# Kernel optimization log

Measured on AMD Instinct MI355X. Metric: run time of the kernel, lower is better.

The kernel has to match this reference:

```python
import functools
import jax, jax.numpy as jnp
from jax import lax

D_MODEL = 1024
BATCH = 8
SEQ = 2048
DEPTH = 1
DEC_BATCH = 128
DEC_SEQ = 4
PAST_LEN = 8192
PAGE_SIZE = 128

RET_HEADS = 4
RET_DK = 128
RET_DV = 256
RET_CHUNK = 128
MLA_HEADS = 8
MLA_Q_LORA = 384
MLA_KV_LORA = 256
MLA_D_NOPE = 128
MLA_D_ROPE = 64
MLA_D_V = 128
MLA_Q_BLOCK = 128
N_MEM = 256
X_HEADS = 4
X_HD = 64
N_BRANCH = 3
D_FF = -(-8 * D_MODEL // (3 * 256)) * 256
ROPE_BASE = 10000.0
RMS_EPS = 1e-6
IN_SIZES = (RET_HEADS * RET_DK, RET_HEADS * RET_DK, RET_HEADS * RET_DV, RET_HEADS * RET_DV,
            MLA_Q_LORA, MLA_KV_LORA, MLA_D_ROPE, X_HEADS * X_HD, N_BRANCH * D_MODEL)
D_IN = (2 * RET_HEADS * RET_DK + 2 * RET_HEADS * RET_DV + MLA_Q_LORA + MLA_KV_LORA
        + MLA_D_ROPE + X_HEADS * X_HD + N_BRANCH * D_MODEL)


def rms_norm(x, g):
    xf = x.astype(jnp.float32)
    y = xf * lax.rsqrt(jnp.mean(xf * xf, axis=-1, keepdims=True) + RMS_EPS)
    return (y * g.astype(jnp.float32)).astype(x.dtype)


def rope(x, pos):
    half = x.shape[-1] // 2
    inv = ROPE_BASE ** (-jnp.arange(half, dtype=jnp.float32) / half)
    ang = pos.astype(jnp.float32)[:, None] * inv[None, :]
    cos, sin = jnp.cos(ang)[:, None, :], jnp.sin(ang)[:, None, :]
    xf = x.astype(jnp.float32)
    x1, x2 = xf[..., :half], xf[..., half:]
    return jnp.concatenate([x1 * cos - x2 * sin, x1 * sin + x2 * cos], axis=-1).astype(x.dtype)


def split_cols(z):
    out, off = [], 0
    for n in IN_SIZES:
        out.append(z[..., off:off + n])
        off += n
    return out


def ret_log_gamma():
    return jnp.log1p(-jnp.exp2(-5.0 - jnp.arange(RET_HEADS, dtype=jnp.float32)))


def retention_chunk(q, k, v, s):
    L = q.shape[2]
    lg = ret_log_gamma()
    i = jnp.arange(L, dtype=jnp.float32)
    diff = i[:, None] - i[None, :]
    decay = jnp.where(diff[None] >= 0, jnp.exp(jnp.maximum(diff, 0.0)[None] * lg[:, None, None]), 0.0)
    q_dec = jnp.exp((i[None, :] + 1.0) * lg[:, None])
    k_dec = jnp.exp((L - 1.0 - i[None, :]) * lg[:, None])
    inner = jnp.einsum('bhid,bhjd->bhij', q, k) * decay
    o = (jnp.einsum('bhij,bhje->bhie', inner, v)
         + jnp.einsum('bhid,bhde->bhie', q * q_dec[None, :, :, None], s))
    s_new = (s * jnp.exp(L * lg)[None, :, None, None]
             + jnp.einsum('bhjd,bhje->bhde', k * k_dec[None, :, :, None], v))
    return o, s_new


def retention_prompt(q, k, v):
    b, S = q.shape[:2]
    nc = S // RET_CHUNK

    def to_chunks(t):
        return t.reshape(b, nc, RET_CHUNK, RET_HEADS, t.shape[-1]).transpose(1, 0, 3, 2, 4)

    def step(s, xs):
        qc, kc, vc = xs
        o, s = retention_chunk(qc, kc, vc, s)
        return s, o

    s0 = jnp.zeros((b, RET_HEADS, RET_DK, RET_DV), jnp.float32)
    s_fin, o = lax.scan(step, s0, (to_chunks(q), to_chunks(k), to_chunks(v)))
    o = o.transpose(1, 0, 3, 2, 4).reshape(b, S, RET_HEADS, RET_DV)
    return o, s_fin


def retention_sample(q, k, v, s0):
    tr = lambda t: t.transpose(0, 2, 1, 3)
    o, s = retention_chunk(tr(q), tr(k), tr(v), s0)
    return tr(o), s


def mla_prompt_attend(q_lat, q_pe, ckv, kpe):
    b, S = q_lat.shape[:2]
    nb = S // MLA_Q_BLOCK
    scale = (MLA_D_NOPE + MLA_D_ROPE) ** -0.5
    kpos = jnp.arange(S)

    def blk(xs):
        ql, qp, start = xs
        s = jnp.einsum('bqhl,bkl->bhqk', ql, ckv) + jnp.einsum('bqhr,bkr->bhqk', qp, kpe)
        qpos = start + jnp.arange(MLA_Q_BLOCK)
        mask = kpos[None, :] <= qpos[:, None]
        s = jnp.where(mask, s.astype(jnp.float32) * scale, -jnp.inf)
        p = jax.nn.softmax(s, axis=-1).astype(ckv.dtype)
        return jnp.einsum('bhqk,bkl->bqhl', p, ckv)

    def to_blocks(t):
        return t.reshape(b, nb, MLA_Q_BLOCK, *t.shape[2:]).swapaxes(0, 1)

    o = lax.map(blk, (to_blocks(q_lat), to_blocks(q_pe), jnp.arange(nb) * MLA_Q_BLOCK))
    return o.swapaxes(0, 1).reshape(b, S, MLA_HEADS, MLA_KV_LORA)


def mla_sample_attend(q_lat, q_pe, ckv_new, kpe_new, ckv_past, kpe_past):
    T = q_lat.shape[1]
    P = ckv_past.shape[1]
    scale = (MLA_D_NOPE + MLA_D_ROPE) ** -0.5
    s_past = (jnp.einsum('bqhl,bkl->bhqk', q_lat, ckv_past)
              + jnp.einsum('bqhr,bkr->bhqk', q_pe, kpe_past)).astype(jnp.float32) * scale
    s_new = (jnp.einsum('bqhl,bkl->bhqk', q_lat, ckv_new)
             + jnp.einsum('bqhr,bkr->bhqk', q_pe, kpe_new)).astype(jnp.float32) * scale
    causal = jnp.arange(T)[None, :] <= jnp.arange(T)[:, None]
    s_new = jnp.where(causal, s_new, -jnp.inf)
    p = jax.nn.softmax(jnp.concatenate([s_past, s_new], axis=-1), axis=-1)
    p_past = p[..., :P].astype(ckv_past.dtype)
    p_new = p[..., P:].astype(ckv_new.dtype)
    return (jnp.einsum('bhqk,bkl->bqhl', p_past, ckv_past)
            + jnp.einsum('bhqk,bkl->bqhl', p_new, ckv_new))


def mem_kv(mem, p):
    b, m, _ = mem.shape
    mn = rms_norm(mem, p['norm_mem'])
    k = (mn @ p['w_mem_k']).reshape(b, m, X_HEADS, X_HD)
    v = (mn @ p['w_mem_v']).reshape(b, m, X_HEADS, X_HD)
    return k, v


def mem_attend(q, mk, mv):
    s = jnp.einsum('bshd,bmhd->bhsm', q, mk).astype(jnp.float32) * (X_HD ** -0.5)
    p = jax.nn.softmax(s, axis=-1).astype(mv.dtype)
    return jnp.einsum('bhsm,bmhd->bshd', p, mv)


def decoder_layer(x, pos, mem_k, mem_v, p, ret_fn, mla_fn):
    b, s, _ = x.shape
    u = rms_norm(x, p['norm_mix_pre'])
    rq, rk, rv, rg, cq, ckv, kpe, xq, gates = split_cols(u @ p['w_in'])

    rq = rope(rq.reshape(b, s, RET_HEADS, RET_DK), pos).astype(jnp.float32)
    rk = rope(rk.reshape(b, s, RET_HEADS, RET_DK), pos).astype(jnp.float32) * (RET_DK ** -0.5)
    rv = rv.reshape(b, s, RET_HEADS, RET_DV).astype(jnp.float32)
    o_ret, ret_state = ret_fn(rq, rk, rv)
    o_ret = o_ret * lax.rsqrt(jnp.mean(o_ret * o_ret, axis=-1, keepdims=True) + RMS_EPS)
    o_ret = (jax.nn.silu(rg.astype(jnp.float32)) * o_ret.reshape(b, s, RET_HEADS * RET_DV)).astype(x.dtype)
    a_ret = o_ret @ p['w_ret_o']

    cq = rms_norm(cq, p['norm_q_lat'])
    q = (cq @ p['w_uq']).reshape(b, s, MLA_HEADS, MLA_D_NOPE + MLA_D_ROPE)
    q_nope, q_pe = q[..., :MLA_D_NOPE], rope(q[..., MLA_D_NOPE:], pos)
    q_lat = jnp.einsum('bshd,hld->bshl', q_nope, p['w_uk'])
    ckv = rms_norm(ckv, p['norm_kv_lat'])
    kpe = rope(kpe[:, :, None, :], pos)[:, :, 0, :]
    o_lat = mla_fn(q_lat, q_pe, ckv, kpe)
    o_mla = jnp.einsum('bshl,hld->bshd', o_lat, p['w_uv']).reshape(b, s, MLA_HEADS * MLA_D_V)
    a_mla = o_mla @ p['w_mla_o']

    o_x = mem_attend(xq.reshape(b, s, X_HEADS, X_HD), mem_k, mem_v).reshape(b, s, X_HEADS * X_HD)
    a_x = o_x @ p['w_x_o']

    g = jax.nn.sigmoid(gates.astype(jnp.float32)).reshape(b, s, N_BRANCH, D_MODEL)
    mixed = (g[:, :, 0] * a_ret + g[:, :, 1] * a_mla + g[:, :, 2] * a_x).astype(x.dtype)
    h = x + rms_norm(mixed @ p['w_out'], p['norm_mix_post'])
    f = rms_norm(h, p['norm_ffn_pre'])
    f = (jax.nn.silu(f @ p['w_ffn_gate']) * (f @ p['w_ffn_up'])) @ p['w_ffn_down']
    y = h + rms_norm(f, p['norm_ffn_post'])
    return y, ret_state, ckv, kpe


def setup_inputs(seed: int = 0) -> dict:
    key = jax.random.key(seed)
    ks = jax.random.split(key, 32)
    n_pages = PAST_LEN // PAGE_SIZE
    n_used = DEC_BATCH * n_pages
    n_pool = n_used + max(1, n_used // 4)

    def nrm(i, shape, scale=1.0):
        return jax.random.normal(ks[i], shape, jnp.float32) * scale

    def gain(i, n):
        return 1.0 + nrm(i, (DEPTH, n), 0.05)

    page_table = jax.random.permutation(ks[5], n_pool)[:n_used].reshape(DEC_BATCH, n_pages).astype(jnp.int32)
    return {
        'x_prompt': nrm(0, (BATCH, SEQ, D_MODEL)),
        'x_sample': nrm(1, (DEC_BATCH, DEC_SEQ, D_MODEL)),
        'mem_prompt': nrm(2, (BATCH, N_MEM, D_MODEL)),
        'cache_ckv': nrm(3, (DEPTH, n_pool, PAGE_SIZE, MLA_KV_LORA)),
        'cache_kpe': nrm(4, (DEPTH, n_pool, PAGE_SIZE, MLA_D_ROPE)),
        'page_table': page_table,
        'state_ret': nrm(6, (DEPTH, DEC_BATCH, RET_HEADS, RET_DK, RET_DV), 0.5),
        'cache_mem_k': nrm(7, (DEPTH, DEC_BATCH, N_MEM, X_HEADS, X_HD)),
        'cache_mem_v': nrm(8, (DEPTH, DEC_BATCH, N_MEM, X_HEADS, X_HD)),
        'norm_mix_pre': gain(9, D_MODEL),
        'norm_mix_post': gain(10, D_MODEL),
        'norm_ffn_pre': gain(11, D_MODEL),
        'norm_ffn_post': gain(12, D_MODEL),
        'norm_mem': gain(13, D_MODEL),
        'norm_q_lat': gain(14, MLA_Q_LORA),
        'norm_kv_lat': gain(15, MLA_KV_LORA),
        'w_in': nrm(16, (DEPTH, D_MODEL, D_IN), D_MODEL ** -0.5),
        'w_uq': nrm(17, (DEPTH, MLA_Q_LORA, MLA_HEADS * (MLA_D_NOPE + MLA_D_ROPE)), MLA_Q_LORA ** -0.5),
        'w_uk': nrm(18, (DEPTH, MLA_HEADS, MLA_KV_LORA, MLA_D_NOPE), MLA_KV_LORA ** -0.5),
        'w_uv': nrm(19, (DEPTH, MLA_HEADS, MLA_KV_LORA, MLA_D_V), MLA_KV_LORA ** -0.5),
        'w_mem_k': nrm(20, (DEPTH, D_MODEL, X_HEADS * X_HD), D_MODEL ** -0.5),
        'w_mem_v': nrm(21, (DEPTH, D_MODEL, X_HEADS * X_HD), D_MODEL ** -0.5),
        'w_ret_o': nrm(22, (DEPTH, RET_HEADS * RET_DV, D_MODEL), (RET_HEADS * RET_DV) ** -0.5),
        'w_mla_o': nrm(23, (DEPTH, MLA_HEADS * MLA_D_V, D_MODEL), (MLA_HEADS * MLA_D_V) ** -0.5),
        'w_x_o': nrm(24, (DEPTH, X_HEADS * X_HD, D_MODEL), (X_HEADS * X_HD) ** -0.5),
        'w_out': nrm(25, (DEPTH, D_MODEL, D_MODEL), D_MODEL ** -0.5),
        'w_ffn_gate': nrm(26, (DEPTH, D_MODEL, D_FF), D_MODEL ** -0.5),
        'w_ffn_up': nrm(27, (DEPTH, D_MODEL, D_FF), D_MODEL ** -0.5),
        'w_ffn_down': nrm(28, (DEPTH, D_FF, D_MODEL), D_FF ** -0.5),
    }


def reference(x_prompt, x_sample, mem_prompt, cache_ckv, cache_kpe, page_table, state_ret,
              cache_mem_k, cache_mem_v, norm_mix_pre, norm_mix_post, norm_ffn_pre, norm_ffn_post,
              norm_mem, norm_q_lat, norm_kv_lat, w_in, w_uq, w_uk, w_uv, w_mem_k, w_mem_v,
              w_ret_o, w_mla_o, w_x_o, w_out, w_ffn_gate, w_ffn_up, w_ffn_down):
    db = x_sample.shape[0]
    past_len = page_table.shape[1] * cache_ckv.shape[2]
    pos_p = jnp.arange(x_prompt.shape[1])
    pos_s = past_len + jnp.arange(x_sample.shape[1])

    y_prompt, y_sample = x_prompt, x_sample
# ... rest of the reference not shown
```

## Files before the change

### kernel.hip

```cpp
#include <hip/hip_runtime.h>
#include <cstdio>
#include <cstdint>

#ifndef PROBE_DUP
#define PROBE_DUP -1
#endif
#ifndef PROBE_SUB
#define PROBE_SUB 0xff
#endif
#ifndef MK_ONE_LAUNCH
#define MK_ONE_LAUNCH 1
#endif

#define LAS __attribute__((address_space(3)))
#define GAS __attribute__((address_space(1)))
#define DI __device__ __forceinline__
typedef float f32x4 __attribute__((ext_vector_type(4)));
typedef __bf16 bf16x2_t __attribute__((ext_vector_type(2)));
typedef float f32x2_t __attribute__((ext_vector_type(2)));
DI unsigned cvtpk(float lo, float hi) { f32x2_t v = {lo, hi}; bf16x2_t b = __builtin_convertvector(v, bf16x2_t); return __builtin_bit_cast(unsigned, b); }

namespace {
constexpr int DM = 1024, NB = 8, SEQ = 2048, NP = NB * SEQ, DB = 128, DS = 4, NS = DB * DS, NT = NP + NS;
constexpr int PAST = 8192, PAGE = 128, NPAGES = PAST / PAGE;
// ... 1298 lines not shown
                        for (int e = 0; e < 4; ++e) { o1[e] = x1[e] * cb[e] - x2[e] * sb[e]; o2[e] = x1[e] * sb[e] + x2[e] * cb[e]; }
                        *(f32x4*)(KPER + (size_t)row * DROPE + 4 * lane) = o1; *(f32x4*)(KPER + (size_t)row * DROPE + 32 + 4 * lane) = o2;
                        float* okpe = row < NP ? out + O_KPEP + (size_t)row * DROPE : out + O_KPES + (size_t)(row - NP) * DROPE;
                        *(f32x4*)(okpe + 4 * lane) = o1; *(f32x4*)(okpe + 32 + 4 * lane) = o2;
                        *(u32x2_t*)(KPERb + (size_t)row * DROPE + 4 * lane) = (u32x2_t){cvtpk(o1[0], o1[1]), cvtpk(o1[2], o1[3])}; *(u32x2_t*)(KPERb + (size_t)row * DROPE + 32 + 4 * lane) = (u32x2_t){cvtpk(o2[0], o2[1]), cvtpk(o2[2], o2[3])};
                    }
                    q1 = q1n; q2 = q2n; k1 = k1n; k2 = k2n; cq8 = cq8n; cv = cvn; p1 = p1n; p2 = p2n; ca = can; sa = san; cb = cbn; sb = sbn; p = pn;
                }
#undef P2_LOAD
            }
            __syncthreads();
            if (prompt) {
#pragma unroll 2
                for (int i = 0; i < 8; ++i) { const int pc = tid + i * NTHREADS, f = pc >> 3, k8 = pc & 7;
                    const LAS bf16_t* c = Kt + (8 * k8) * KTP + f;
                    pg8::u32x4 o; o.x = (unsigned)c[0] | ((unsigned)c[KTP] << 16); o.y = (unsigned)c[2 * KTP] | ((unsigned)c[3 * KTP] << 16);
                    o.z = (unsigned)c[4 * KTP] | ((unsigned)c[5 * KTP] << 16); o.w = (unsigned)c[6 * KTP] | ((unsigned)c[7 * KTP] << 16);
                    *(pg8::u32x4*)(RKtT + (size_t)f * NP + row_base + 8 * k8) = o; }
            }
        }
    }
    if (IN(2)) { PHASE_IDS
        for (int i = bid * NTHREADS + tid; i < NB * NMEM * 256; i += G * NTHREADS) { MKb[i] = f2bf(out[O_MKP + i]);
            const int f = i / (NB * NMEM), r = i - f * (NB * NMEM); MVT[i] = f2bf(out[O_MVP + (size_t)r * 256 + f]); }
    }
    SEAM(2);
    if (IN(3)) { pg8::Gemm g{CQNb, WuqT, NT, 1536, QL, QL, QL}; pg8::StaticOrder S; S.init(NT, 1536, G, bid); pg8::EpiBf16S E{Qb, 1536};
        GEMM_PHASE(pg8::EpiBf16S, ldsb, g, S, E);
        __syncthreads();
        { pg8::Gemm g2{CKVNb, WukT, NP, 1024, KVL, KVL, KVL}; pg8::StaticOrder S2; S2.init(NP, 1024, G, bid); pg8::EpiBf16S E2{KN, 1024}; GEMM_PHASE(pg8::EpiBf16S, ldsb, g2, S2, E2); }
        __syncthreads();
        { pg8::Gemm g3{WuvT, CKVNb, 1024, NP, KVL, KVL, KVL}; pg8::StaticOrder S3; S3.init(1024, NP, G, bid); pg8::EpiBf16S E3{VT, NP}; GEMM_PHASE(pg8::EpiBf16S, ldsb, g3, S3, E3); }
        ret_state_phase(ldsb, RVT, RKtT, UT, bid, G); }
    SEAM(3);
    if (IN(4)) { PHASE_IDS
        for (int idx = bid * NTHREADS + tid; idx < NB * RH * 8192; idx += G * NTHREADS) {
            const int bh = idx >> 13, e = (idx & 8191) * 4; const float g128 = __expf(128.f * lg_gamma(bh & 3));
            f32x4 u[16];
#pragma unroll
            for (int c = 0; c < 16; ++c) u[c] = __builtin_nontemporal_load((const f32x4*)(UT + (size_t)(bh * 16 + c) * 32768 + e));
            f32x4 sp = {0.f, 0.f, 0.f, 0.f}, S = sp;
#pragma unroll
            for (int c = 0; c < 16; ++c) { *(u32x2_t*)(SPT + (size_t)(bh * 16 + c) * 32768 + e) = (u32x2_t){cvtpk(sp[0], sp[1]), cvtpk(sp[2], sp[3])}; S = sp + u[c]; sp = S * g128; }
            const int dv = e >> 7, dk = e & 127; float* o_ = out + O_RETP + (size_t)bh * 32768 + (size_t)dk * RDV + dv;
            o_[0] = S[0]; o_[RDV] = S[1]; o_[2 * RDV] = S[2]; o_[3 * RDV] = S[3];
        }
        {
            const int hd = lane >> 3, f4 = (lane & 7) * 4;
            u32x2_t x1, x2; f32x4 cb, sb;
#define P4_LOAD(r_, X1_, X2_, C_, S_) do { const bf16_t* q_ = Qb + (size_t)(r_) * 1536 + hd * DQH + DNOPE + f4; X1_ = *(const u32x2_t*)q_; X2_ = *(const u32x2_t*)(q_ + 32); \
            const int p_ = pos_index(r_); C_ = *(const f32x4*)(COSB + p_ * 32 + f4); S_ = *(const f32x4*)(SINB + p_ * 32 + f4); } while (0)
            int row = gw;
            if (row < NT) P4_LOAD(row, x1, x2, cb, sb);
            for (; row < NT; row += NGW) {
                u32x2_t x1n, x2n; f32x4 cbn, sbn; const int nr = row + NGW;
                if (nr < NT) P4_LOAD(nr, x1n, x2n, cbn, sbn);
                const float a0 = __builtin_bit_cast(float, x1.x << 16), a1 = __builtin_bit_cast(float, x1.x & 0xffff0000u), a2 = __builtin_bit_cast(float, x1.y << 16), a3 = __builtin_bit_cast(float, x1.y & 0xffff0000u);
                const float b0 = __builtin_bit_cast(float, x2.x << 16), b1 = __builtin_bit_cast(float, x2.x & 0xffff0000u), b2 = __builtin_bit_cast(float, x2.y << 16), b3 = __builtin_bit_cast(float, x2.y & 0xffff0000u);
                bf16_t* o_ = QPEb + (size_t)row * 512 + hd * DROPE + f4;
                *(u32x2_t*)o_ = (u32x2_t){cvtpk(a0 * cb[0] - b0 * sb[0], a1 * cb[1] - b1 * sb[1]), cvtpk(a2 * cb[2] - b2 * sb[2], a3 * cb[3] - b3 * sb[3])};
                *(u32x2_t*)(o_ + 32) = (u32x2_t){cvtpk(a0 * sb[0] + b0 * cb[0], a1 * sb[1] + b1 * cb[1]), cvtpk(a2 * sb[2] + b2 * cb[2], a3 * sb[3] + b3 * cb[3])};
                x1 = x1n; x2 = x2n; cb = cbn; sb = sbn;
            }
#undef P4_LOAD
        }
        for (int wt = gw; wt < MH * 16 * 2; wt += NGW) {
            const int lh = wt & 1, rb = (wt >> 1) & 15, head = wt >> 5; const int l31 = lane & 31, h8 = lane >> 5;
            f32x16 acc[4];
#pragma unroll
            for (int k_ = 0; k_ < 4; ++k_)
#pragma unroll
                for (int i = 0; i < 16; ++i) acc[k_][i] = 0.f;
            const bf16_t* ap = Qb + ((size_t)NP + 32 * rb + l31) * 1536 + head * DQH + 8 * h8;
            const bf16_t* bp = WukB + ((size_t)head * KVL + 128 * lh + l31) * DNOPE + 8 * h8;
#pragma unroll
            for (int s_ = 0; s_ < 8; ++s_) { const bf16x8 a = *(const bf16x8*)(ap + 16 * s_);
#pragma unroll
                for (int k_ = 0; k_ < 4; ++k_) { const bf16x8 b_ = *(const bf16x8*)(bp + (size_t)(32 * k_) * DNOPE + 16 * s_); acc[k_] = MFMA32(a, b_, acc[k_]); } }
#pragma unroll
            for (int k_ = 0; k_ < 4; ++k_)
#pragma unroll
                for (int i = 0; i < 16; ++i) QLATb[(size_t)(32 * rb + crow(i, h8)) * 2048 + head * KVL + 128 * lh + 32 * k_ + l31] = f2bf(acc[k_][i]);
        }
    }
    SEAM(4);
    if (IN(5)) { PHASE_IDS
        auto compute_units = [&]() __attribute__((always_inline)) {
        if (args.sub & 2) for (int it = bid; it < NB * MH * 4; it += G) {
            const int pr = __builtin_amdgcn_readfirstlane(it & 3), hh = __builtin_amdgcn_readfirstlane((it >> 2) & 7), b = __builtin_amdgcn_readfirstlane(it >> 5);
#pragma unroll 1
            for (int half = 0; half < 2; ++half) { const int qb = __builtin_amdgcn_readfirstlane(half ? pr : 7 - pr); const size_t row0 = (size_t)b * SEQ + qb * 256;
                SrcMlaP src{KN, KPERb, VT, Qb, QPEb, b, hh, row0};
                flash_unit<192, 128, true>(ldsb, src, qb * 256, 4 * (qb + 1), CATb + row0 * CATLD + 1024 + hh * DVH, CATLD, 0.07216878364870322f * 1.4426950408889634f); }
        }
        if (args.sub & 4) ret_out_phase(ldsb, RQt, RKt, RVT, SPT, ORET, bid, G);
        if (args.sub & 16) for (int it = bid; it < NB * XH * 8; it += G) {
            const int qb = __builtin_amdgcn_readfirstlane(it & 7), hh = __builtin_amdgcn_readfirstlane((it >> 3) & 3), b = __builtin_amdgcn_readfirstlane(it >> 5); const size_t row0 = (size_t)b * SEQ + qb * 256;
            SrcMemP src{MKb, MVT, Zb + C_XQ, b, hh, row0};
            flash_unit<64, 64, false>(ldsb, src, 0, 4, CATb + row0 * CATLD + 2048 + hh * XHD, CATLD, 0.125f * 1.4426950408889634f);
        }
        };
        const bool compute_first = ((bid >> 3) & 1) != 0;
        if (compute_first) compute_units();
        if (args.sub & 1) for (int it = bid; it < DB * MS_NSPLIT; it += G) { const int split = __builtin_amdgcn_readfirstlane(it % MS_NSPLIT), b = __builtin_amdgcn_readfirstlane(it / MS_NSPLIT);
            mla_sample_unit(ldsb, cache_ckv, cache_kpe, page_table, QLATb, QPEb, PO, PML, b, split, 0.07216878364870322f * 1.4426950408889634f); }
        if (args.sub & 8) for (int it = bid; it < DB * RH; it += G) {
            const int h = it & 3, b = it >> 2; const float lg = lg_gamma(h);
            const float* s0 = state_ret + (size_t)it * RDK * RDV;
            float* so = out + O_RETS + (size_t)it * RDK * RDV;
            LAS float* inner = lds;
            LAS float* qk = lds + 16;
            LAS float* vls = lds + 1040;
            LAS float* red = lds + 2064;
            f32x4 sv[16], vv[4];
#pragma unroll
            for (int r = 0; r < 16; ++r) sv[r] = __builtin_nontemporal_load((const f32x4*)(s0 + (size_t)(wave + 8 * r) * RDV + 4 * lane));
#pragma unroll
            for (int j = 0; j < DS; ++j) { const u32x2_t t_ = *(const u32x2_t*)(Zb + ((size_t)NP + b * DS + j) * ZLD + C_RV + h * RDV + 4 * lane); vv[j] = (f32x4){BLO(t_.x), BHI(t_.x), BLO(t_.y), BHI(t_.y)}; }
            __syncthreads();
            for (int i = tid; i < 1024; i += NTHREADS) { const int which = i >> 9, ti = (i >> 7) & 3, d = i & 127; const size_t row = (size_t)NP + b * DS + ti;
                qk[i] = which ? RK[row * 512 + h * RDK + d] : RQ[row * 512 + h * RDK + d]; }
            if (wave == 0) {
#pragma unroll
                for (int j = 0; j < DS; ++j) *(LAS f32x4*)(vls + j * 256 + 4 * lane) = vv[j]; }
            __syncthreads();
            for (int pr = wave; pr < 16; pr += NWAVES) { const int i = pr >> 2, j = pr & 3;
                float s_ = qk[i * 128 + lane] * qk[512 + j * 128 + lane] + qk[i * 128 + 64 + lane] * qk[512 + j * 128 + 64 + lane];
                s_ = wave_sum(s_);
                if (lane == 0) inner[pr] = (j <= i) ? s_ * __expf((float)(i - j) * lg) : 0.f; }
            const float g4 = __expf(4.f * lg), gk0 = __expf(3.f * lg), gk1 = __expf(2.f * lg), gk2 = __expf(lg);
            f32x4 po[4];
#pragma unroll
            for (int i = 0; i < 4; ++i) po[i] = (f32x4){0.f, 0.f, 0.f, 0.f};
#pragma unroll
            for (int r = 0; r < 16; ++r) { const int d = wave + 8 * r; const f32x4 sx = sv[r];
                f32x4 a = sx * g4 + (gk0 * qk[512 + d]) * vv[0] + (gk1 * qk[512 + 128 + d]) * vv[1] + (gk2 * qk[512 + 256 + d]) * vv[2] + qk[512 + 384 + d] * vv[3];
                __builtin_nontemporal_store(a, (f32x4*)(so + (size_t)d * RDV + 4 * lane));
#pragma unroll
                for (int i = 0; i < 4; ++i) po[i] += qk[i * 128 + d] * sx; }
#pragma unroll
            for (int i = 0; i < 4; ++i) *(LAS f32x4*)(red + (wave * 4 + i) * 256 + 4 * lane) = po[i];
            __syncthreads();
            {
                const int i = tid >> 7, e2 = (tid & 127) * 2;
                float o0 = 0.f, o1 = 0.f;
#pragma unroll
                for (int w_ = 0; w_ < NWAVES; ++w_) { o0 += red[(w_ * 4 + i) * 256 + e2]; o1 += red[(w_ * 4 + i) * 256 + e2 + 1]; }
                const float gi = __expf((float)(i + 1) * lg); o0 *= gi; o1 *= gi;
#pragma unroll
                for (int j = 0; j < DS; ++j) { const float w_ = inner[i * 4 + j]; o0 += w_ * vls[j * 256 + e2]; o1 += w_ * vls[j * 256 + e2 + 1]; }
                *(f32x2_t*)(ORET + ((size_t)NP + b * DS + i) * 1024 + h * RDV + e2) = (f32x2_t){o0, o1};
            }
        }
        if (args.sub & 32) for (int b = bid; b < DB; b += G) {
            LAS float* sc = lds;
            LAS float* red = lds + 4096;
            const float* kb_ = cache_mem_k + (size_t)b * NMEM * 256; const float* vb_ = cache_mem_v + (size_t)b * NMEM * 256;
            f32x4 qr[4];
#pragma unroll
            for (int q = 0; q < DS; ++q) { const u32x2_t t_ = *(const u32x2_t*)(Zb + ((size_t)NP + b * DS + q) * ZLD + C_XQ + 4 * lane); qr[q] = (f32x4){BLO(t_.x), BHI(t_.x), BLO(t_.y), BHI(t_.y)}; }
            __syncthreads();
#pragma unroll 8
            for (int kk = 0; kk < 32; ++kk) { const int key = 32 * wave + kk; const f32x4 kv = __builtin_nontemporal_load((const f32x4*)(kb_ + (size_t)key * 256 + 4 * lane));
                float pq[4];
#pragma unroll
                for (int q = 0; q < 4; ++q) { float a = kv[0] * qr[q][0] + kv[1] * qr[q][1] + kv[2] * qr[q][2] + kv[3] * qr[q][3];
                    a += __shfl_xor(a, 1); a += __shfl_xor(a, 2); a += __shfl_xor(a, 4); a += __shfl_xor(a, 8); pq[q] = a; }
                if ((lane & 15) == 0) {
#pragma unroll
                    for (int q = 0; q < 4; ++q) sc[(q * 4 + (lane >> 4)) * 256 + key] = pq[q] * (0.125f * 1.4426950408889634f); } }
            __syncthreads();
            for (int rr = wave * 2; rr < wave * 2 + 2; ++rr) {
                f32x4 v = *(LAS f32x4*)(sc + rr * 256 + 4 * lane);
                const float mx = wave_max(fmaxf(fmaxf(v[0], v[1]), fmaxf(v[2], v[3])));
#pragma unroll
                for (int e = 0; e < 4; ++e) v[e] = __builtin_amdgcn_exp2f(v[e] - mx);
                const float inv = 1.f / wave_sum(v[0] + v[1] + v[2] + v[3]);
                *(LAS f32x4*)(sc + rr * 256 + 4 * lane) = v * inv; }
            __syncthreads();
            f32x4 acc[4];
#pragma unroll
            for (int q = 0; q < 4; ++q) acc[q] = (f32x4){0.f, 0.f, 0.f, 0.f};
#pragma unroll 8
            for (int kk = 0; kk < 32; ++kk) { const int key = 32 * wave + kk; const f32x4 vv = __builtin_nontemporal_load((const f32x4*)(vb_ + (size_t)key * 256 + 4 * lane));
#pragma unroll
                for (int q = 0; q < 4; ++q) acc[q] += sc[(q * 4 + (lane >> 4)) * 256 + key] * vv; }
#pragma unroll
            for (int q = 0; q < 4; ++q) *(LAS f32x4*)(red + (wave * 4 + q) * 256 + 4 * lane) = acc[q];
            __syncthreads();
            { const int q = tid >> 7, e2 = (tid & 127) * 2; float o0 = 0.f, o1 = 0.f;
#pragma unroll
              for (int w_ = 0; w_ < NWAVES; ++w_) { o0 += red[(w_ * 4 + q) * 256 + e2]; o1 += red[(w_ * 4 + q) * 256 + e2 + 1]; }
              *(unsigned*)(CATb + ((size_t)NP + b * DS + q) * CATLD + 2048 + e2) = cvtpk(o0, o1); }
        }
            if (!compute_first) compute_units();
    }
    SEAM(5);
    if (IN(6)) { PHASE_IDS
        for (int task = bid; task < (NS / 32) * MH; task += G) {
            const int head = task & 7, rb = task >> 3, b = 8 * rb + wave; const float c2 = 0.07216878364870322f * 1.4426950408889634f;
            constexpr int OLP = 264;
            LAS bf16_t* ol = (LAS bf16_t*)ldsb;
            __syncthreads();
            float kn[DS][5];
#pragma unroll
            for (int j = 0; j < DS; ++j) { const size_t krow = (size_t)NP + b * DS + j;
#pragma unroll
                for (int c = 0; c < 5; ++c) { const int d = lane + 64 * c; kn[j][c] = d < KVL ? CKVN[krow * KVL + d] : KPER[krow * DROPE + (d - KVL)]; } }
#pragma unroll
            for (int t = 0; t < DS; ++t) {
                const int qi = t * 8 + head; const size_t qrow = (size_t)b * DS + t;
                float qv[5];
#pragma unroll
                for (int c = 0; c < 5; ++c) { const int d = lane + 64 * c; const bf16_t raw = d < KVL ? QLATb[qrow * 2048 + head * KVL + d] : QPEb[(NP + qrow) * 512 + head * DROPE + (d - KVL)];
                    qv[c] = __builtin_bit_cast(float, (unsigned)raw << 16); }
                float sc[DS]; float M = -INFINITY;
#pragma unroll
                for (int j = 0; j < DS; ++j) { float a_ = 0.f;
#pragma unroll
                    for (int c = 0; c < 5; ++c) a_ += qv[c] * kn[j][c];
                    a_ = wave_sum(a_) * c2; sc[j] = (j <= t) ? a_ : -INFINITY; M = fmaxf(M, sc[j]); }
                float ms[MS_NSPLIT], ls[MS_NSPLIT];
#pragma unroll
                for (int sp = 0; sp < MS_NSPLIT; ++sp) { const int item = b * MS_NSPLIT + sp; ms[sp] = PML[(item * 32 + qi) * 2]; ls[sp] = PML[(item * 32 + qi) * 2 + 1]; M = fmaxf(M, ms[sp]); }
                float L = 0.f; float acc[4] = {0.f, 0.f, 0.f, 0.f};
#pragma unroll
                for (int sp = 0; sp < MS_NSPLIT; ++sp) { const int item = b * MS_NSPLIT + sp; const float wgt = __builtin_amdgcn_exp2f(ms[sp] - M); L += ls[sp] * wgt;
#pragma unroll
                    for (int c = 0; c < 4; ++c) acc[c] += wgt * PO[((size_t)item * 32 + qi) * KVL + lane + 64 * c]; }
#pragma unroll
                for (int j = 0; j < DS; ++j) { const float wgt = __builtin_amdgcn_exp2f(sc[j] - M); L += wgt;
#pragma unroll
                    for (int c = 0; c < 4; ++c) acc[c] += wgt * kn[j][c]; }
                const float inv = 1.f / L;
#pragma unroll
                for (int c = 0; c < 4; ++c) ol[(4 * wave + t) * OLP + lane + 64 * c] = f2bf(acc[c] * inv);
            }
            __syncthreads();
            if (wave < 4) {
                const int l31 = lane & 31, h8 = lane >> 5;
                f32x16 acc;
#pragma unroll
                for (int i = 0; i < 16; ++i) acc[i] = 0.f;
                const bf16_t* bp = WuvT + (size_t)(head * DVH + 32 * wave + l31) * KVL + 8 * h8;
#pragma unroll
                for (int s_ = 0; s_ < 16; ++s_) { const bf16x8 a_ = *(const LAS bf16x8*)(ol + l31 * OLP + 16 * s_ + 8 * h8); const bf16x8 b_ = *(const bf16x8*)(bp + 16 * s_); acc = MFMA32(a_, b_, acc); }
#pragma unroll
                for (int i = 0; i < 16; ++i) CATb[((size_t)NP + 32 * rb + crow(i, h8)) * CATLD + 1024 + head * DVH + 32 * wave + l31] = f2bf(acc[i]);
            }
        }
        {
            f32x4 a[4]; u32x2_t gz[4];
#define P6_LOAD(r_, A_, B_) do { _Pragma("unroll") for (int j_ = 0; j_ < 4; ++j_) { A_[j_] = *(const f32x4*)(ORET + (size_t)(r_) * 1024 + 4 * lane + 256 * j_); \
                                                                              B_[j_] = *(const u32x2_t*)(SRGb + (size_t)(r_) * 1024 + 4 * lane + 256 * j_); } } while (0)
            int row = gw;
            if (row < NT) P6_LOAD(row, a, gz);
            for (; row < NT; row += NGW) {
                f32x4 an[4]; u32x2_t gn[4]; const int nr = row + NGW;
                if (nr < NT) P6_LOAD(nr, an, gn);
#pragma unroll
                for (int j = 0; j < 4; ++j) {
                    const float ss = wave_sum(a[j][0] * a[j][0] + a[j][1] * a[j][1] + a[j][2] * a[j][2] + a[j][3] * a[j][3]);
                    const float r = rsqrtf(ss * (1.f / RDV) + EPS);
                    float o_[4];
#pragma unroll
                    for (int e = 0; e < 4; ++e) { const unsigned gw_ = e < 2 ? gz[j].x : gz[j].y; o_[e] = __builtin_bit_cast(float, (e & 1) ? (gw_ & 0xffff0000u) : (gw_ << 16)) * a[j][e] * r; }
                    *(u32x2_t*)(CATb + (size_t)row * CATLD + 4 * lane + 256 * j) = (u32x2_t){cvtpk(o_[0], o_[1]), cvtpk(o_[2], o_[3])};
                }
#pragma unroll
                for (int j = 0; j < 4; ++j) { a[j] = an[j]; gz[j] = gn[j]; }
            }
#undef P6_LOAD
        }
    }
    SEAM(6);
    if (IN(7)) {
        { pg8::StaticOrder S; S.init(NP, 1024, G, bid); pg8::Gemm g{CATb, WcatT, NP, 1024, CATLD, CATLD, CATLD}; pg8::EpiGate3 E{SGb, MIXb, 1024, 16, 32};
          pg8::gemm_phase<pg8::EpiGate3, pg8::StaticOrder, true, true>(ldsb, g, S, E); }
        __syncthreads();
        { pg8::Gemm g{CATb, WcatT, NT, 1024, 256, CATLD, CATLD, 256}; pg8::SplitOrder SS{9, bid}; pg8::EpiPart E{PART}; GEMM_SPLIT(ldsb, g, SS, E); }
    }
    SEAM(7);
    if (IN(8)) { PHASE_IDS
        for (int i = bid * NTHREADS + tid; i < NS * 256; i += G * NTHREADS) { const int r = i >> 8, c4 = (i & 255) * 4; const size_t o_ = (size_t)r * 1024 + c4;
            f32x4 mix = {0.f, 0.f, 0.f, 0.f};
#pragma unroll
            for (int br = 0; br < 3; ++br) { f32x4 a = *(const f32x4*)(PART + (size_t)(br == 2 ? 8 : 4 * br) * (512 * 1024) + o_);
                if (br < 2) {
#pragma unroll
                    for (int k_ = 1; k_ < 4; ++k_) a += *(const f32x4*)(PART + (size_t)(4 * br + k_) * (512 * 1024) + o_); }
                const u32x2_t gq = *(const u32x2_t*)(SGb + (size_t)(NP + r) * 3072 + br * 1024 + c4);
                mix[0] += a[0] * __builtin_bit_cast(float, gq.x << 16); mix[1] += a[1] * __builtin_bit_cast(float, gq.x & 0xffff0000u);
                mix[2] += a[2] * __builtin_bit_cast(float, gq.y << 16); mix[3] += a[3] * __builtin_bit_cast(float, gq.y & 0xffff0000u); }
            *(u32x2_t*)(MIXb + (size_t)(NP + r) * 1024 + c4) = (u32x2_t){cvtpk(mix[0], mix[1]), cvtpk(mix[2], mix[3])}; }
    }
    SEAM(8);
    if (IN(9)) { pg8::Gemm g{MIXb, WoT, NP, 1024, 1024, 1024, 1024}; pg8::StaticOrder S; S.init(NP, 1024, G, bid); pg8::EpiBf16S E{HPb, 1024};
        GEMM_PHASE(pg8::EpiBf16S, ldsb, g, S, E);
        __syncthreads();
        { pg8::Gemm g2{MIXb, WoT, NT, 1024, 256, 1024, 1024, 256}; pg8::SplitOrder SS{4, bid}; pg8::EpiPart E2{PART}; GEMM_SPLIT(ldsb, g2, SS, E2); } }
    SEAM(9);
    if (IN(10)) { PHASE_IDS
        f32x4 gp[4], gf[4], a[4], b[4];
#pragma unroll
        for (int j = 0; j < 4; ++j) { gp[j] = *(const f32x4*)(g_mix_post + 4 * lane + 256 * j); gf[j] = *(const f32x4*)(g_ffn_pre + 4 * lane + 256 * j); }
#define P10_LOAD(r_, A_, B_) do { const float* xr_ = (r_) < NP ? x_prompt + (size_t)(r_) * DM : x_sample + (size_t)((r_) - NP) * DM; \
        _Pragma("unroll") for (int j_ = 0; j_ < 4; ++j_) { B_[j_] = *(const f32x4*)(xr_ + 4 * lane + 256 * j_); \
            if ((r_) < NP) { const u32x2_t h_ = *(const u32x2_t*)(HPb + (size_t)(r_) * DM + 4 * lane + 256 * j_); A_[j_] = bf4_to_f32(h_.x, h_.y); } \
            else { const float* p_ = PART + (size_t)((r_) - NP) * DM + 4 * lane + 256 * j_; A_[j_] = (*(const f32x4*)p_ + *(const f32x4*)(p_ + 512 * 1024)) + (*(const f32x4*)(p_ + 2 * 512 * 1024) + *(const f32x4*)(p_ + 3 * 512 * 1024)); } } } while (0)
        int row = gw;
        if (row < NT) P10_LOAD(row, a, b);
        for (; row < NT; row += NGW) {
            f32x4 an[4], bn[4]; const int nr = row + NGW;
            if (nr < NT) P10_LOAD(nr, an, bn);
            float ss = 0.f;
#pragma unroll
            for (int j = 0; j < 4; ++j) ss += a[j][0] * a[j][0] + a[j][1] * a[j][1] + a[j][2] * a[j][2] + a[j][3] * a[j][3];
            float r = rsqrtf(wave_sum(ss) * (1.f / DM) + EPS); ss = 0.f;
#pragma unroll
            for (int j = 0; j < 4; ++j) { a[j] = b[j] + a[j] * r * gp[j]; *(u32x2_t*)(Hb + (size_t)row * DM + 4 * lane + 256 * j) = (u32x2_t){cvtpk(a[j][0], a[j][1]), cvtpk(a[j][2], a[j][3])};
                ss += a[j][0] * a[j][0] + a[j][1] * a[j][1] + a[j][2] * a[j][2] + a[j][3] * a[j][3]; }
            r = rsqrtf(wave_sum(ss) * (1.f / DM) + EPS);
#pragma unroll
            for (int j = 0; j < 4; ++j) { const f32x4 f_ = a[j] * r * gf[j]; *(u32x2_t*)(Fb + (size_t)row * DM + 4 * lane + 256 * j) = (u32x2_t){cvtpk(f_[0], f_[1]), cvtpk(f_[2], f_[3])}; }
#pragma unroll
            for (int j = 0; j < 4; ++j) { a[j] = an[j]; b[j] = bn[j]; }
        }
#undef P10_LOAD
    }
    SEAM(10);
    if (IN(11)) {
        pg8::Gemm g{Fb, WguT, NT, 2 * DFF, 1024, 1024, 1024}; pg8::StaticOrder S; S.init(NT, 2 * DFF, G, bid); pg8::EpiSwiGLU E{ACTb, DFF};
        GEMM_PHASE(pg8::EpiSwiGLU, ldsb, g, S, E);
    }
    SEAM(11);
    if (IN(13)) { pg8::Gemm g{ACTb, WdT, NP, 1024, DFF, DFF, DFF}; pg8::StaticOrder S; S.init(NP, 1024, G, bid); pg8::EpiBf16S E{FOb, 1024};
        GEMM_PHASE(pg8::EpiBf16S, ldsb, g, S, E);
        __syncthreads();
        { pg8::Gemm g2{ACTb, WdT, NT, 1024, 256, DFF, DFF, 256}; pg8::SplitOrder SS{11, bid}; pg8::EpiPart E2{PART}; GEMM_SPLIT(ldsb, g2, SS, E2); } }
    SEAM(13);
    if (IN(14)) { PHASE_IDS
        f32x4 gp[4], a[4], b[4];
#pragma unroll
        for (int j = 0; j < 4; ++j) gp[j] = *(const f32x4*)(g_ffn_post + 4 * lane + 256 * j);
#define P14_LOAD(r_, A_, B_) do { _Pragma("unroll") for (int j_ = 0; j_ < 4; ++j_) { { const u32x2_t h_ = *(const u32x2_t*)(Hb + (size_t)(r_) * DM + 4 * lane + 256 * j_); B_[j_] = bf4_to_f32(h_.x, h_.y); } \
            if ((r_) < NP) { const u32x2_t f_ = *(const u32x2_t*)(FOb + (size_t)(r_) * DM + 4 * lane + 256 * j_); A_[j_] = bf4_to_f32(f_.x, f_.y); } \
            else { const float* p_ = PART + (size_t)((r_) - NP) * DM + 4 * lane + 256 * j_; f32x4 a_ = *(const f32x4*)p_; \
                _Pragma("unroll") for (int k_ = 1; k_ < 11; ++k_) a_ += *(const f32x4*)(p_ + (size_t)k_ * 512 * 1024); A_[j_] = a_; } } } while (0)
// ... 156 lines not shown
```

Baseline: 1.476 ms.

## Split decode memory cross-attention into two head-pair tasks and prefetch K/V into registers

The sample-side cross-attention into memory tokens now runs as two tasks per batch row, one per pair of heads (128 of the 256 channels), which doubles the number of independent work items spread across blocks. Each wave handles two keys at once with half-wave lanes, and loads all 16 K rows into registers up front. It then reuses the same registers to prefetch V before the softmax barrier, so global loads overlap with the reductions. The cost is higher register pressure (16 f32x4 held live) and a final shuffle to pack bf16 pairs.

Result: no change. 1.469 ms (-0.4%).

```diff
diff --git a/kernel.hip b/kernel.hip
--- a/kernel.hip
+++ b/kernel.hip
@@ -1474,48 +1474,55 @@
                 *(f32x2_t*)(ORET + ((size_t)NP + b * DS + i) * 1024 + h * RDV + e2) = (f32x2_t){o0, o1};
             }
         }
-        if (args.sub & 32) for (int b = bid; b < DB; b += G) {
+        if (args.sub & 32) for (int it = bid; it < DB * 2; it += G) {
+            const int hp = it & 1, b = it >> 1, kh = lane >> 5, hl = (lane >> 4) & 1;
             LAS float* sc = lds;
-            LAS float* red = lds + 4096;
-            const float* kb_ = cache_mem_k + (size_t)b * NMEM * 256; const float* vb_ = cache_mem_v + (size_t)b * NMEM * 256;
+            LAS float* red = lds + 2048;
+            const float* kb_ = cache_mem_k + (size_t)b * NMEM * 256 + hp * 128 + 4 * (lane & 31); const float* vb_ = cache_mem_v + (size_t)b * NMEM * 256 + hp * 128 + 4 * (lane & 31);
             f32x4 qr[4];
 #pragma unroll
-            for (int q = 0; q < DS; ++q) { const u32x2_t t_ = *(const u32x2_t*)(Zb + ((size_t)NP + b * DS + q) * ZLD + C_XQ + 4 * lane); qr[q] = (f32x4){BLO(t_.x), BHI(t_.x), BLO(t_.y), BHI(t_.y)}; }
+            for (int q = 0; q < DS; ++q) { const u32x2_t t_ = *(const u32x2_t*)(Zb + ((size_t)NP + b * DS + q) * ZLD + C_XQ + hp * 128 + 4 * (lane & 31)); qr[q] = (f32x4){BLO(t_.x), BHI(t_.x), BLO(t_.y), BHI(t_.y)}; }
             __syncthreads();
-#pragma unroll 8
-            for (int kk = 0; kk < 32; ++kk) { const int key = 32 * wave + kk; const f32x4 kv = __builtin_nontemporal_load((const f32x4*)(kb_ + (size_t)key * 256 + 4 * lane));
+            f32x4 kv[16];
+#pragma unroll
+            for (int kk = 0; kk < 16; ++kk) kv[kk] = __builtin_nontemporal_load((const f32x4*)(kb_ + (size_t)(32 * wave + 2 * kk + kh) * 256));
+#pragma unroll
+            for (int kk = 0; kk < 16; ++kk) { const int key = 32 * wave + 2 * kk + kh;
                 float pq[4];
 #pragma unroll
-                for (int q = 0; q < 4; ++q) { float a = kv[0] * qr[q][0] + kv[1] * qr[q][1] + kv[2] * qr[q][2] + kv[3] * qr[q][3];
+                for (int q = 0; q < 4; ++q) { float a = kv[kk][0] * qr[q][0] + kv[kk][1] * qr[q][1] + kv[kk][2] * qr[q][2] + kv[kk][3] * qr[q][3];
                     a += __shfl_xor(a, 1); a += __shfl_xor(a, 2); a += __shfl_xor(a, 4); a += __shfl_xor(a, 8); pq[q] = a; }
                 if ((lane & 15) == 0) {
 #pragma unroll
-                    for (int q = 0; q < 4; ++q) sc[(q * 4 + (lane >> 4)) * 256 + key] = pq[q] * (0.125f * 1.4426950408889634f); } }
+                    for (int q = 0; q < 4; ++q) sc[(q * 2 + hl) * 256 + key] = pq[q] * (0.125f * 1.4426950408889634f); } }
+#pragma unroll
+            for (int kk = 0; kk < 16; ++kk) kv[kk] = __builtin_nontemporal_load((const f32x4*)(vb_ + (size_t)(32 * wave + 2 * kk + kh) * 256));
             __syncthreads();
-            for (int rr = wave * 2; rr < wave * 2 + 2; ++rr) {
-                f32x4 v = *(LAS f32x4*)(sc + rr * 256 + 4 * lane);
+            {
+                f32x4 v = *(LAS f32x4*)(sc + wave * 256 + 4 * lane);
                 const float mx = wave_max(fmaxf(fmaxf(v[0], v[1]), fmaxf(v[2], v[3])));
 #pragma unroll
                 for (int e = 0; e < 4; ++e) v[e] = __builtin_amdgcn_exp2f(v[e] - mx);
                 const float inv = 1.f / wave_sum(v[0] + v[1] + v[2] + v[3]);
-                *(LAS f32x4*)(sc + rr * 256 + 4 * lane) = v * inv; }
+                *(LAS f32x4*)(sc + wave * 256 + 4 * lane) = v * inv; }
             __syncthreads();
             f32x4 acc[4];
 #pragma unroll
             for (int q = 0; q < 4; ++q) acc[q] = (f32x4){0.f, 0.f, 0.f, 0.f};
-#pragma unroll 8
-            for (int kk = 0; kk < 32; ++kk) { const int key = 32 * wave + kk; const f32x4 vv = __builtin_nontemporal_load((const f32x4*)(vb_ + (size_t)key * 256 + 4 * lane));
-#pragma unroll
-                for (int q = 0; q < 4; ++q) acc[q] += sc[(q * 4 + (lane >> 4)) * 256 + key] * vv; }
-#pragma unroll
-            for (int q = 0; q < 4; ++q) *(LAS f32x4*)(red + (wave * 4 + q) * 256 + 4 * lane) = acc[q];
+#pragma unroll
+            for (int kk = 0; kk < 16; ++kk) { const int key = 32 * wave + 2 * kk + kh;
+#pragma unroll
+                for (int q = 0; q < 4; ++q) acc[q] += sc[(q * 2 + hl) * 256 + key] * kv[kk]; }
+#pragma unroll
+            for (int q = 0; q < 4; ++q) *(LAS f32x4*)(red + ((wave * 2 + kh) * 4 + q) * 128 + 4 * (lane & 31)) = acc[q];
             __syncthreads();
-            { const int q = tid >> 7, e2 = (tid & 127) * 2; float o0 = 0.f, o1 = 0.f;
-#pragma unroll
-              for (int w_ = 0; w_ < NWAVES; ++w_) { o0 += red[(w_ * 4 + q) * 256 + e2]; o1 += red[(w_ * 4 + q) * 256 + e2 + 1]; }
-              *(unsigned*)(CATb + ((size_t)NP + b * DS + q) * CATLD + 2048 + e2) = cvtpk(o0, o1); }
-        }
-            if (!compute_first) compute_units();
+            { const int q = tid >> 7, e = tid & 127; float o0 = 0.f;
+#pragma unroll
+              for (int w_ = 0; w_ < 2 * NWAVES; ++w_) o0 += red[(w_ * 4 + q) * 128 + e];
+              const float o1 = __shfl_xor(o0, 1);
+              if ((tid & 1) == 0) *(unsigned*)(CATb + ((size_t)NP + b * DS + q) * CATLD + 2048 + hp * 128 + e) = cvtpk(o0, o1); }
+        }
+        if (!compute_first) compute_units();
     }
     SEAM(5);
     if (IN(6)) { PHASE_IDS
```
